# Kernel tuning notes

Hardware: AMD Instinct MI355X
Metric: run time of the kernel (lower is better)

## Reference

```python
"""One layer of a bidirectional hybrid encoder, applied to two request batches with the same weights.

Layer (macaron, pre-RMSNorm everywhere):
  x = x + 1/2 * SwiGLU_1(RMSNorm(x))
  h = RMSNorm(x)
  [qA|kA|vA|qB|kB|vB] = h @ w_in           (one combined input projection)
  branch A: grouped-query attention, QK-norm, 2-D axial rotary over the token grid
  branch B: differential attention (two softmax maps, learned lambda), QK-norm, partial rotary
  yA = oA @ w_o_a, yB = oB @ w_o_b           (each branch to D_MODEL)
  [gA|gB] = sigmoid(h @ w_branch_gate)       (per-channel gate per branch)
  x = x + (gA * yA + gB * yB) @ w_out
  x = x + 1/2 * SwiGLU_2(RMSNorm(x))
All attention is bidirectional (no mask), swept in 128-query blocks.

Inputs:  x_prompt (BATCH, SEQ, D_MODEL), x_sample (DEC_BATCH, DEC_SEQ, D_MODEL), weights.
Outputs: (y_prompt (BATCH, SEQ, D_MODEL), y_sample (DEC_BATCH, DEC_SEQ, D_MODEL)).
"""
import math
import jax, jax.numpy as jnp
from jax import lax
import numpy as np

D_MODEL = 1024
BATCH = 2
SEQ = 8192
DEPTH = 1
DEC_BATCH = 8
DEC_SEQ = 4096

HEAD_DIM = 64
A_HEADS = 8
A_KV_HEADS = 2
A_GROUP = A_HEADS // A_KV_HEADS
A_Q_W = A_HEADS * HEAD_DIM
A_KV_W = A_KV_HEADS * HEAD_DIM
A_OUT_W = A_Q_W
B_HEADS = 4
B_QK_W = B_HEADS * 2 * HEAD_DIM
B_V_DIM = 2 * HEAD_DIM
B_V_W = B_HEADS * B_V_DIM
IN_W = A_Q_W + 2 * A_KV_W + 2 * B_QK_W + B_V_W
D_FF = 2816
GRID_W = 64
AXIAL_THETA = 10000.0
ROPE_THETA = 500000.0
ROPE_DIM = HEAD_DIM // 4
Q_BLOCK = 128
RMS_EPS = 1e-6
SCALE = 1.0 / math.sqrt(HEAD_DIM)


def rms_norm(x, g):
    xf = x.astype(jnp.float32)
    y = xf * lax.rsqrt(jnp.mean(xf * xf, axis=-1, keepdims=True) + RMS_EPS)
    return (y * g.astype(jnp.float32)).astype(x.dtype)


def swiglu(h, w_gate, w_up, w_down):
    return (jax.nn.silu(h @ w_gate) * (h @ w_up)) @ w_down


def rotate(x, ang):
    m = ang.shape[-1]
    cos = jnp.cos(ang)[:, None, :]
    sin = jnp.sin(ang)[:, None, :]
    xf = x.astype(jnp.float32)
    x1, x2 = xf[..., :m], xf[..., m:]
    return jnp.concatenate([x1 * cos - x2 * sin, x2 * cos + x1 * sin], axis=-1).astype(x.dtype)


def axial_angles(seq_len):
    rows = seq_len // GRID_W
    row = jnp.repeat(jnp.arange(rows, dtype=jnp.float32), GRID_W)
    col = jnp.tile(jnp.arange(GRID_W, dtype=jnp.float32), rows)
    half = HEAD_DIM // 2
    inv = AXIAL_THETA ** (-jnp.arange(0, half, 2, dtype=jnp.float32) / half)
    return jnp.concatenate([row[:, None] * inv, col[:, None] * inv], axis=-1)


def partial_angles(seq_len):
    inv = ROPE_THETA ** (-jnp.arange(0, ROPE_DIM, 2, dtype=jnp.float32) / ROPE_DIM)
    pos = jnp.arange(seq_len, dtype=jnp.float32)
    return pos[:, None] * inv


def gqa_attention(q, k, v):
    bsz, seq_len = q.shape[0], q.shape[1]
    nb = seq_len // Q_BLOCK
    qb = q.reshape(bsz, nb, Q_BLOCK, A_KV_HEADS, A_GROUP, HEAD_DIM).transpose(1, 0, 2, 3, 4, 5)

    def block(qi):
        s = jnp.einsum('bqhgd,bkhd->bhgqk', qi, k).astype(jnp.float32) * SCALE
        p = jax.nn.softmax(s, axis=-1)
        return jnp.einsum('bhgqk,bkhd->bqhgd', p.astype(v.dtype), v)

    o = lax.map(block, qb)
    return o.transpose(1, 0, 2, 3, 4, 5).reshape(bsz, seq_len, A_OUT_W)


def diff_attention(q1, q2, k1, k2, v, lam):
    bsz, seq_len = q1.shape[0], q1.shape[1]
    nb = seq_len // Q_BLOCK

    def to_blocks(t):
        return t.reshape(bsz, nb, Q_BLOCK, B_HEADS, HEAD_DIM).transpose(1, 0, 2, 3, 4)

    def block(qs):
        a, b = qs
        s1 = jnp.einsum('bqhd,bkhd->bhqk', a, k1).astype(jnp.float32) * SCALE
        s2 = jnp.einsum('bqhd,bkhd->bhqk', b, k2).astype(jnp.float32) * SCALE
        p = jax.nn.softmax(s1, axis=-1) - lam * jax.nn.softmax(s2, axis=-1)
        return jnp.einsum('bhqk,bkhe->bqhe', p.astype(v.dtype), v)

    o = lax.map(block, (to_blocks(q1), to_blocks(q2)))
    return o.transpose(1, 0, 2, 3, 4).reshape(bsz, seq_len, B_HEADS, B_V_DIM)


def token_mix(h, w_in, w_branch_gate, a_q_norm, a_k_norm, b_q_norm, b_k_norm,
              b_lambda_q1, b_lambda_k1, b_lambda_q2, b_lambda_k2, b_out_norm,
              w_o_a, w_o_b, w_out, lam_init):
    bsz, seq_len, _ = h.shape
    proj = h @ w_in
    cuts = np.cumsum([A_Q_W, A_KV_W, A_KV_W, B_QK_W, B_QK_W]).tolist()
    qa, ka, va, qb, kb, vb = jnp.split(proj, cuts, axis=-1)

    ang_ax = axial_angles(seq_len)
    qa = rotate(rms_norm(qa.reshape(bsz, seq_len, A_HEADS, HEAD_DIM), a_q_norm), ang_ax)
    ka = rotate(rms_norm(ka.reshape(bsz, seq_len, A_KV_HEADS, HEAD_DIM), a_k_norm), ang_ax)
    va = va.reshape(bsz, seq_len, A_KV_HEADS, HEAD_DIM)
    oa = gqa_attention(qa, ka, va)

    ang_p = partial_angles(seq_len)

    def prep(t, g):
        t = rms_norm(t.reshape(bsz, seq_len, 2 * B_HEADS, HEAD_DIM), g)
        t = jnp.concatenate([rotate(t[..., :ROPE_DIM], ang_p), t[..., ROPE_DIM:]], axis=-1)
        t = t.reshape(bsz, seq_len, B_HEADS, 2, HEAD_DIM)
        return t[..., 0, :], t[..., 1, :]

    q1, q2 = prep(qb, b_q_norm)
    k1, k2 = prep(kb, b_k_norm)
    vb = vb.reshape(bsz, seq_len, B_HEADS, B_V_DIM)
    f32 = jnp.float32
    lam = (jnp.exp(jnp.sum(b_lambda_q1.astype(f32) * b_lambda_k1.astype(f32)))
           - jnp.exp(jnp.sum(b_lambda_q2.astype(f32) * b_lambda_k2.astype(f32))) + lam_init)
    ob = diff_attention(q1, q2, k1, k2, vb, lam)
    ob = (rms_norm(ob, b_out_norm) * (1.0 - lam_init)).reshape(bsz, seq_len, B_V_W)

    ya = oa @ w_o_a
    yb = ob @ w_o_b
    gates = jax.nn.sigmoid(h @ w_branch_gate)
    ga, gb = gates[..., :D_MODEL], gates[..., D_MODEL:]
    return (ga * ya + gb * yb) @ w_out


def run_trunk(x, ffn1_norm, ffn1_w_gate, ffn1_w_up, ffn1_w_down, mix_norm, w_in, w_branch_gate,
              a_q_norm, a_k_norm, b_q_norm, b_k_norm, b_lambda_q1, b_lambda_k1, b_lambda_q2,
              b_lambda_k2, b_out_norm, w_o_a, w_o_b, w_out,
              ffn2_norm, ffn2_w_gate, ffn2_w_up, ffn2_w_down):
    for l in range(DEPTH):
        lam_init = 0.8 - 0.6 * math.exp(-0.3 * l)
        x = x + 0.5 * swiglu(rms_norm(x, ffn1_norm[l]), ffn1_w_gate[l], ffn1_w_up[l], ffn1_w_down[l])
        h = rms_norm(x, mix_norm[l])
        x = x + token_mix(h, w_in[l], w_branch_gate[l], a_q_norm[l], a_k_norm[l], b_q_norm[l],
                          b_k_norm[l], b_lambda_q1[l], b_lambda_k1[l], b_lambda_q2[l],
                          b_lambda_k2[l], b_out_norm[l], w_o_a[l], w_o_b[l], w_out[l], lam_init)
        x = x + 0.5 * swiglu(rms_norm(x, ffn2_norm[l]), ffn2_w_gate[l], ffn2_w_up[l], ffn2_w_down[l])
    return x


def setup_inputs(seed: int = 0) -> dict:
    key = jax.random.key(seed)
    ks = jax.random.split(key, 32)
    f32 = jnp.float32

    def w(k, fan_in, fan_out):
        return jax.random.normal(k, (DEPTH, fan_in, fan_out), f32) * fan_in ** -0.5

    def gain(k, n):
        return 1.0 + 0.02 * jax.random.normal(k, (DEPTH, n), f32)

    def small(k, n):
        return 0.1 * jax.random.normal(k, (DEPTH, n), f32)

    return {
        "x_prompt": jax.random.normal(ks[0], (BATCH, SEQ, D_MODEL), f32),
        "x_sample": jax.random.normal(ks[1], (DEC_BATCH, DEC_SEQ, D_MODEL), f32),
        "ffn1_norm": gain(ks[2], D_MODEL),
        "ffn1_w_gate": w(ks[3], D_MODEL, D_FF),
        "ffn1_w_up": w(ks[4], D_MODEL, D_FF),
        "ffn1_w_down": w(ks[5], D_FF, D_MODEL),
        "mix_norm": gain(ks[6], D_MODEL),
        "w_in": w(ks[7], D_MODEL, IN_W),
        "w_branch_gate": w(ks[8], D_MODEL, 2 * D_MODEL),
        "a_q_norm": gain(ks[9], HEAD_DIM),
        "a_k_norm": gain(ks[10], HEAD_DIM),
        "b_q_norm": gain(ks[11], HEAD_DIM),
        "b_k_norm": gain(ks[12], HEAD_DIM),
        "b_lambda_q1": small(ks[13], HEAD_DIM),
        "b_lambda_k1": small(ks[14], HEAD_DIM),
        "b_lambda_q2": small(ks[15], HEAD_DIM),
        "b_lambda_k2": small(ks[16], HEAD_DIM),
        "b_out_norm": gain(ks[17], B_V_DIM),
        "w_o_a": w(ks[18], A_OUT_W, D_MODEL),
        "w_o_b": w(ks[19], B_V_W, D_MODEL),
        "w_out": w(ks[20], D_MODEL, D_MODEL),
        "ffn2_norm": gain(ks[21], D_MODEL),
        "ffn2_w_gate": w(ks[22], D_MODEL, D_FF),
        "ffn2_w_up": w(ks[23], D_MODEL, D_FF),
        "ffn2_w_down": w(ks[24], D_FF, D_MODEL),
    }


def reference(x_prompt, x_sample, ffn1_norm, ffn1_w_gate, ffn1_w_up, ffn1_w_down, mix_norm, w_in,
              w_branch_gate, a_q_norm, a_k_norm, b_q_norm, b_k_norm, b_lambda_q1, b_lambda_k1,
              b_lambda_q2, b_lambda_k2, b_out_norm, w_o_a, w_o_b, w_out,
              ffn2_norm, ffn2_w_gate, ffn2_w_up, ffn2_w_down):
    y_prompt = run_trunk(x_prompt, ffn1_norm, ffn1_w_gate, ffn1_w_up, ffn1_w_down, mix_norm, w_in,
                         w_branch_gate, a_q_norm, a_k_norm, b_q_norm, b_k_norm, b_lambda_q1,
                         b_lambda_k1, b_lambda_q2, b_lambda_k2, b_out_norm, w_o_a, w_o_b, w_out,
                         ffn2_norm, ffn2_w_gate, ffn2_w_up, ffn2_w_down)
    y_sample = run_trunk(x_sample, ffn1_norm, ffn1_w_gate, ffn1_w_up, ffn1_w_down, mix_norm, w_in,
                         w_branch_gate, a_q_norm, a_k_norm, b_q_norm, b_k_norm, b_lambda_q1,
                         b_lambda_k1, b_lambda_q2, b_lambda_k2, b_out_norm, w_o_a, w_o_b, w_out,
                         ffn2_norm, ffn2_w_gate, ffn2_w_up, ffn2_w_down)
    return (y_prompt, y_sample)
```

## Files before the change

### kernel.hip

```cpp
#include <hip/hip_runtime.h>
#include <hip/hip_cooperative_groups.h>
#include <hip/hip_bf16.h>
#include <cstdio>
#include <cstdint>
#include <cmath>
namespace cg = cooperative_groups;

constexpr int DM = 1024, DFF = 2816;
constexpr int M_P = 2 * 8192, M_S = 8 * 4096, MROWS = M_P + M_S;
constexpr int QOP = 1024;
constexpr int KVP = 1280;
constexpr float RMS_EPS = 1e-6f;
constexpr float LAM_INIT = 0.2f;

namespace pg8 {
#define PG8_LAS __attribute__((address_space(3)))
typedef unsigned short bf16_t;
typedef short bf16x8 __attribute__((ext_vector_type(8)));
typedef float f32x4 __attribute__((ext_vector_type(4)));
typedef unsigned u32x4 __attribute__((ext_vector_type(4)));
typedef unsigned u32x2 __attribute__((ext_vector_type(2)));
constexpr int BM = 256, BK = 64, HALF = 128, HTB = HALF * BK * 2, STAGE_BYTES = 8 * HTB, NXCD = 8, WGM = 8;

__host__ __device__ __forceinline__ int lds_byte(int r, int c) { const int st = (r >> 4) * 2 + (c >> 5), rr = r & 15, cc = c & 31, ob = rr * 64 + cc * 2; return st * 1024 + (ob ^ (((ob >> 9) & 1) << 5)); }
__host__ __device__ __forceinline__ void stage_rc(int b, int& R, int& C) { const int st = b / 1024, sb = b % 1024, swz = sb ^ (((sb >> 9) & 1) << 5); R = (st >> 1) * 16 + swz / 64; C = (st & 1) * 32 + (swz % 64) / 2; }
__host__ __device__ __forceinline__ int perm32(int rho) { const int n = rho >> 4, i = rho & 15; return 8 * (i >> 2) + 4 * n + (i & 3); }

struct Unit { int pm, pn; };
struct Gemm { const bf16_t* A; const bf16_t* Bt; int M, N, K, lda; };

struct StaticOrder {
    int nM, nN, nwg, G, c;
    __host__ __device__ void init(int M, int N, int G_, int c_) { nM = M / BM; nN = N / BM; nwg = nM * nN; G = G_; c = c_; }
    __host__ __device__ bool next(int i, Unit& u) const {
        const long L = (long)i * G + c; if (L >= nwg) return false;
        int wgid = (int)L; { const int q = nwg / NXCD, r = nwg % NXCD, xcd = wgid % NXCD, off = wgid / NXCD; wgid = (xcd < r ? xcd * (q + 1) : r * (q + 1) + (xcd - r) * q) + off; }
        const int nig = WGM * nN, gid = wgid / nig, fm = gid * WGM, gsz = (nM - fm) < WGM ? (nM - fm) : WGM;
        u.pm = fm + ((wgid % nig) % gsz); u.pn = (wgid % nig) / gsz; return true;
    }
};

__device__ __forceinline__ unsigned cvt_pk_bf16(float lo, float hi) { unsigned r; asm volatile("v_cvt_pk_bf16_f32 %0, %1, %2" : "=v"(r) : "v"(lo), "v"(hi)); return r; }
__device__ __forceinline__ float bf_lo(unsigned w) { return __uint_as_float(w << 16); }
__device__ __forceinline__ float bf_hi(unsigned w) { return __uint_as_float(w & 0xffff0000u); }
__device__ __forceinline__ float sigmoidf_(float v) { return __builtin_amdgcn_rcpf(1.0f + __builtin_amdgcn_exp2f(-1.4426950408889634f * v)); }
__device__ __forceinline__ float rstd_of(const float* ssq, int row) {
    const f32x4* p = (const f32x4*)ssq + row; const f32x4 s = (p[0] + p[MROWS]) + (p[2 * MROWS] + p[3 * MROWS]);
    return 1.0f / sqrtf(((s[0] + s[1]) + (s[2] + s[3])) * (1.0f / 1024.0f) + RMS_EPS); }


struct EpiSwiGLU {
    bf16_t* H; const float* ssq;
    __device__ __forceinline__ void operator()(const f32x4 (&acc)[2][2][4][2], const Unit& u, int wr, int wc, int fr, int fq) const {
        const int row0 = u.pm * BM + wr * 64 + fr, colh = u.pn * 128 + wc * 32 + 8 * fq;
#pragma unroll
        for (int ai = 0; ai < 2; ++ai)
#pragma unroll
            for (int m = 0; m < 4; ++m) {
                const int row = row0 + ai * HALF + m * 16;
                const float rs = ssq ? rstd_of(ssq, row) : 1.0f;
                float h[8];
#pragma unroll
// ... 92 lines not shown
                *(u32x4*)(base + (size_t)row * pitch) = w0; *(u32x4*)(base + (size_t)row * pitch + 32) = w1;
            }
    }
};
struct EpiGate {
    bf16_t* G; const float* ssq;
    __device__ __forceinline__ void operator()(const f32x4 (&acc)[2][2][4][2], const Unit& u, int wr, int wc, int fr, int fq) const {
        const int row0 = u.pm * BM + wr * 64 + fr;
        bf16_t* base = G + u.pn * BM + wc * 32 + 8 * fq;
#pragma unroll
        for (int ai = 0; ai < 2; ++ai)
#pragma unroll
            for (int m = 0; m < 4; ++m) {
                const int row = row0 + ai * HALF + m * 16;
                const float rs = rstd_of(ssq, row);
#pragma unroll
                for (int bj = 0; bj < 2; ++bj) {
                    float v[8];
#pragma unroll
                    for (int n = 0; n < 2; ++n)
#pragma unroll
                        for (int e = 0; e < 4; ++e) v[n * 4 + e] = acc[ai][bj][m][n][e] * rs;
                    u32x4 w; w.x = cvt_pk_bf16(v[0], v[1]); w.y = cvt_pk_bf16(v[2], v[3]); w.z = cvt_pk_bf16(v[4], v[5]); w.w = cvt_pk_bf16(v[6], v[7]);
                    *(u32x4*)(base + (size_t)row * 2048 + bj * HALF) = w;
                }
            }
    }
};
struct EpiMerge {
    const bf16_t* G; bf16_t* T;
    __device__ __forceinline__ void operator()(const f32x4 (&acc)[2][2][4][2], const Unit& u, int wr, int wc, int fr, int fq) const {
        const int row0 = u.pm * BM + wr * 64 + fr;
        const bf16_t* gb_ = G + u.pn * BM + wc * 32 + 8 * fq;
        bf16_t* tb = T + u.pn * 128 + wc * 32 + 8 * fq;
#pragma unroll
        for (int ai = 0; ai < 2; ++ai)
#pragma unroll
            for (int m = 0; m < 4; ++m) {
                const int row = row0 + ai * HALF + m * 16;
                const u32x4 ga = *(const u32x4*)(gb_ + (size_t)row * 2048), gb = *(const u32x4*)(gb_ + (size_t)row * 2048 + HALF);
                const f32x4 a0 = acc[ai][0][m][0], a1 = acc[ai][0][m][1], b0 = acc[ai][1][m][0], b1 = acc[ai][1][m][1];
                float t[8];
                t[0] = sigmoidf_(bf_lo(ga.x)) * a0[0] + sigmoidf_(bf_lo(gb.x)) * b0[0]; t[1] = sigmoidf_(bf_hi(ga.x)) * a0[1] + sigmoidf_(bf_hi(gb.x)) * b0[1];
                t[2] = sigmoidf_(bf_lo(ga.y)) * a0[2] + sigmoidf_(bf_lo(gb.y)) * b0[2]; t[3] = sigmoidf_(bf_hi(ga.y)) * a0[3] + sigmoidf_(bf_hi(gb.y)) * b0[3];
                t[4] = sigmoidf_(bf_lo(ga.z)) * a1[0] + sigmoidf_(bf_lo(gb.z)) * b1[0]; t[5] = sigmoidf_(bf_hi(ga.z)) * a1[1] + sigmoidf_(bf_hi(gb.z)) * b1[1];
                t[6] = sigmoidf_(bf_lo(ga.w)) * a1[2] + sigmoidf_(bf_lo(gb.w)) * b1[2]; t[7] = sigmoidf_(bf_hi(ga.w)) * a1[3] + sigmoidf_(bf_hi(gb.w)) * b1[3];
                u32x4 w; w.x = cvt_pk_bf16(t[0], t[1]); w.y = cvt_pk_bf16(t[2], t[3]); w.z = cvt_pk_bf16(t[4], t[5]); w.w = cvt_pk_bf16(t[6], t[7]);
                *(u32x4*)(tb + (size_t)row * DM) = w;
            }
    }
};

template <class Epi, bool ALIGN_EPI = true, bool BLOCKDIAG = false>
__device__ __forceinline__ void gemm_phase(PG8_LAS unsigned char* lds, const Gemm g, const StaticOrder& S, const Epi& E) {
    int tid_ = threadIdx.x; asm volatile("" : "+v"(tid_));
    const int tid = tid_, wid = __builtin_amdgcn_readfirstlane(tid >> 6), lane = tid & 63, wr = wid >> 2, wc = wid & 3, fr = lane & 15, fq = lane >> 4;
    const int K = g.K, nt = K / BK;
    unsigned voffA[2], voffB[2];
#pragma unroll
    for (int i = 0; i < 2; ++i) { int R, C; stage_rc(tid * 16 + i * 8192, R, C); const int Rb = (R & ~31) + perm32(R & 31);
        voffA[i] = (unsigned)(R * g.lda + C) * 2u; voffB[i] = (unsigned)(Rb * K + C) * 2u; }
    const size_t kstep = (size_t)(BK * 2);
    const size_t hstepA = (size_t)HALF * g.lda * 2, tstepA = 2 * hstepA;
    const size_t hstepB = (size_t)HALF * K * 2, tstepB = 2 * hstepB;
    const unsigned ldsw = (unsigned)wid * 1024u;
    const int aoff = lds_byte(wr * 64 + fr, fq * 8), boff = lds_byte(wc * 32 + fr, fq * 8);
#define PG8_SA(b, h) (((b) * 2 + (h)) * HTB)
#define PG8_SB(b, h) ((4 + (b) * 2 + (h)) * HTB)
#define PG8_STAGE(bufoff, gbase, voff) do { _Pragma("unroll") for (int _i = 0; _i < 2; ++_i) \
        __builtin_amdgcn_global_load_lds((const unsigned*)((const char*)(gbase) + (voff)[_i]), (PG8_LAS unsigned*)(lds + (bufoff) + ldsw + _i * 8192), 16, 0, 0); } while (0)
#define PG8_LDA(dst, b, h) do { _Pragma("unroll") for (int m = 0; m < 4; ++m) _Pragma("unroll") for (int k = 0; k < 2; ++k) dst[m][k] = *(const PG8_LAS bf16x8*)(lds + PG8_SA(b, h) + aoff + m * 2048 + k * 1024); } while (0)
#define PG8_LDB(dst, b, h) do { _Pragma("unroll") for (int n = 0; n < 2; ++n) _Pragma("unroll") for (int k = 0; k < 2; ++k) dst[n][k] = *(const PG8_LAS bf16x8*)(lds + PG8_SB(b, h) + boff + n * 2048 + k * 1024); } while (0)
#define PG8_MMA(ai, bj, At, Bt) do { __builtin_amdgcn_s_setprio(1); _Pragma("unroll") for (int m = 0; m < 4; ++m) _Pragma("unroll") for (int n = 0; n < 2; ++n) _Pragma("unroll") for (int k = 0; k < 2; ++k) \
        acc[ai][bj][m][n] = __builtin_amdgcn_mfma_f32_16x16x32_bf16(Bt[n][k], At[m][k], acc[ai][bj][m][n], 0, 0, 0); __builtin_amdgcn_s_setprio(0); } while (0)
#define PG8_WAIT_V(n) asm volatile("s_waitcnt vmcnt(" #n ")" ::: "memory")
#define PG8_WAIT_L(n) asm volatile("s_waitcnt lgkmcnt(" #n ")" ::: "memory")
#define PG8_BAR __builtin_amdgcn_s_barrier()
#define PG8_SCHED __builtin_amdgcn_sched_barrier(0)
#define PG8_MM2(ai, SEL) do { if constexpr ((SEL) != 1) { PG8_MMA(ai, 0, At, B0); } if constexpr ((SEL) != 0) { PG8_MMA(ai, 1, At, B1); } } while (0)
#define PG8_LDB2(b, SEL) do { if constexpr ((SEL) != 1) { PG8_LDB(B0, b, 0); } if constexpr ((SEL) != 0) { PG8_LDB(B1, b, 1); } } while (0)
#define PG8_KLOOP(T0, T1, SEL) for (int t = (T0); t < (T1); t += 2) { \
            const bool last = (t == nt - 2); \
            const char* a1 = cA + (size_t)(t + 1) * kstep; \
            const char* a2 = last ? nA : cA + (size_t)(t + 2) * kstep; const char* b2 = last ? nB : cB + (size_t)(t + 2) * kstep; \
            const char* a3 = a2 + kstep; const char* b3 = b2 + kstep; \
            PG8_LDB2(0, SEL); PG8_SCHED; PG8_LDA(At, 0, 0); PG8_STAGE(PG8_SA(1, 1), a1 + hstepA, voffA); \
            PG8_WAIT_V(8); PG8_WAIT_L(0); PG8_BAR; PG8_MM2(0, SEL); PG8_BAR; PG8_SCHED; \
            PG8_LDA(At, 0, 1); PG8_STAGE(PG8_SB(0, 0), b2, voffB); PG8_STAGE(PG8_SB(0, 1), b2 + hstepB, voffB); PG8_STAGE(PG8_SA(0, 0), a2, voffA); \
            PG8_WAIT_V(8); PG8_WAIT_L(0); PG8_BAR; PG8_MM2(1, SEL); PG8_BAR; PG8_SCHED; \
            PG8_LDB2(1, SEL); PG8_SCHED; PG8_LDA(At, 1, 0); PG8_STAGE(PG8_SA(0, 1), a2 + hstepA, voffA); \
            PG8_WAIT_V(8); PG8_WAIT_L(0); PG8_BAR; PG8_MM2(0, SEL); PG8_BAR; PG8_SCHED; \
            PG8_LDA(At, 1, 1); PG8_STAGE(PG8_SB(1, 0), b3, voffB); PG8_STAGE(PG8_SB(1, 1), b3 + hstepB, voffB); PG8_STAGE(PG8_SA(1, 0), a3, voffA); \
            PG8_WAIT_V(8); PG8_WAIT_L(0); PG8_BAR; PG8_MM2(1, SEL); PG8_BAR; PG8_SCHED; \
 \
        }
    Unit cur, nxt; int ui = 0;
    if (!S.next(0, cur)) return;
    f32x4 acc[2][2][4][2];
#pragma unroll
    for (int a = 0; a < 2; ++a)
#pragma unroll
        for (int b = 0; b < 2; ++b)
#pragma unroll
            for (int m = 0; m < 4; ++m)
#pragma unroll
                for (int n = 0; n < 2; ++n) acc[a][b][m][n] = (f32x4){0.f, 0.f, 0.f, 0.f};
    bf16x8 At[4][2], B0[2][2], B1[2][2];
    const char* cA = (const char*)g.A + (size_t)cur.pm * tstepA; const char* cB = (const char*)g.Bt + (size_t)cur.pn * tstepB;
    PG8_STAGE(PG8_SB(0, 0), cB, voffB); PG8_STAGE(PG8_SB(0, 1), cB + hstepB, voffB); PG8_STAGE(PG8_SA(0, 0), cA, voffA); PG8_STAGE(PG8_SA(0, 1), cA + hstepA, voffA);
    if (wr == 1) PG8_BAR;
    PG8_WAIT_V(2); PG8_BAR;
    PG8_STAGE(PG8_SB(1, 0), cB + kstep, voffB); PG8_STAGE(PG8_SA(1, 0), cA + kstep, voffA); PG8_STAGE(PG8_SB(1, 1), cB + hstepB + kstep, voffB);
    PG8_WAIT_V(6); PG8_BAR;
    for (;;) {
        const bool has_next = S.next(ui + 1, nxt);
        const char* nA = has_next ? (const char*)g.A + (size_t)nxt.pm * tstepA : cA; const char* nB = has_next ? (const char*)g.Bt + (size_t)nxt.pn * tstepB : cB;
        if constexpr (BLOCKDIAG) { PG8_KLOOP(0, nt / 2, 0) PG8_KLOOP(nt / 2, nt, 1) } else { PG8_KLOOP(0, nt, 2) }
// ... 91 lines not shown
    #define PK(k) (bf16x8){lo[k][0],lo[k][1],lo[k][2],lo[k][3],hi[k][0],hi[k][1],hi[k][2],hi[k][3]}
    o[d0]=__builtin_amdgcn_mfma_f32_32x32x16_bf16(pa0,PK(0),o[d0],0,0,0);
    o[d0]=__builtin_amdgcn_mfma_f32_32x32x16_bf16(pa1,PK(1),o[d0],0,0,0);
    o[d0]=__builtin_amdgcn_mfma_f32_32x32x16_bf16(pa2,PK(2),o[d0],0,0,0);
    o[d0]=__builtin_amdgcn_mfma_f32_32x32x16_bf16(pa3,PK(3),o[d0],0,0,0);
    #undef PK
  }
}

template<int THRL,int VM,bool NOMAX> __device__ __forceinline__ void attn_unit(const bf16*Qb,const bf16*__restrict__ Kh,const bf16*__restrict__ Vh,bf16*Ob,const int NT,const int sp,float*wscr,char*shm){
  int tid_=threadIdx.x; asm volatile("":"+v"(tid_));
  const int tid=tid_,lane=tid&63,r32=lane&31,hi=lane>>5; const int wid=__builtin_amdgcn_readfirstlane(tid>>6);
  const bf16*Qw=Qb+(long)(wid*QBLK)*QOP;
  const unsigned lds0=(unsigned)(uintptr_t)shm;
  constexpr int LDS_WS_=LDS_V+3*VM*SLOTB, LDS_OST_=LDS_WS_+NW*64*4;
  float*wsf=(float*)(shm+LDS_WS_)+wid*64;
  const bf16*ksrc=Kh+(long)lane*KVP+wid*8;
  const bf16*vsrc=Vh+(long)(16*(wid&3)+(lane>>2))*KVP+(wid>>2)*32+(lane&3)*8;
  const unsigned kdst=lds0+LDS_K+wid*1024, vdst=lds0+LDS_V+wid*1024;
  #define DMA_K(t,slot) glds16(ksrc+(long)(t)*KVBLK*KVP,(unsigned)__builtin_amdgcn_readfirstlane(kdst+(slot)))
  #define DMA_V(t,slot) do{ glds16(vsrc+(long)(t)*KVBLK*KVP,(unsigned)__builtin_amdgcn_readfirstlane(vdst+VM*(slot))); if constexpr(VM==2) glds16(vsrc+64+(long)(t)*KVBLK*KVP,(unsigned)__builtin_amdgcn_readfirstlane(vdst+VM*(slot)+8192)); }while(0)
  const int vb0=(int)(lds0+LDS_V)+((lane>>4)&1)*32+(lane&3)*8+(4*hi+((lane&15)>>2))*64;
  const char*Kbase=shm+LDS_K; bf16x8 kf[8];
  const lds_cptr shm3=(lds_cptr)shm; const lds_cptr kp0=shm3+LDS_K+hi*1024+r32*16; const lds_cptr vp0=shm3+LDS_V+((lane>>4)&1)*32+(lane&3)*8+(4*hi+((lane&15)>>2))*64;
  if(wid>=4)__builtin_amdgcn_s_setprio(1);
  DMA_K(0,0);DMA_V(0,0);DMA_K(1,SLOTB);
  bf16x8 qr[4];
  #pragma unroll
  for(int d0=0;d0<4;++d0)qr[d0]=*reinterpret_cast<const bf16x8*>(&Qw[(long)r32*QOP+d0*16+hi*8]);
  const lds_cptr qpk=shm3+LDS_OST_+wid*4096+lane*16;
  if constexpr(VM==2){
    #pragma unroll
    for(int d0=0;d0<4;++d0)*(__attribute__((address_space(3))) bf16x8*)(const_cast<__attribute__((address_space(3))) char*>(qpk)+d0*1024)=qr[d0]; }
  constexpr int NO=(VM==1)?3:4;
  const bf16x8 ones8={16256,16256,16256,16256,16256,16256,16256,16256};
  float mhat=0.f,l_reg=0.f;f32x16 o[NO];
  #pragma unroll
  for(int d_=0;d_<NO;++d_)o[d_]=f32x16{};
 f32x16 negm=f32x16{}; if constexpr(VM==1){asm volatile("":"+v"(negm));}
  bool resc=false;
  #define START(P0,P1) do{ resc=false; if constexpr(!NOMAX) { const float rm=rowmax(P0,P1); const float dl=rm; mhat=fadd_s(mhat,dl); \
      _Pragma("unroll") for(int r=0;r<16;++r){P0[r]=fsub_s(P0[r],dl);P1[r]=fsub_s(P1[r],dl);} \
      if constexpr(VM==1){ _Pragma("unroll") for(int r=0;r<16;++r)negm[r]=-mhat; asm volatile("":"+v"(negm)); } } \
    _Pragma("unroll") for(int r=0;r<16;++r)P0[r]=__builtin_amdgcn_exp2f(P0[r]); }while(0)
  #define RESC() do{ if(!NOMAX&&resc){ asm volatile("s_waitcnt lgkmcnt(0)":::"memory"); \
      _Pragma("unroll") for(int d_=0;d_<NO;++d_) _Pragma("unroll") for(int r=0;r<16;++r)o[d_][r]*=wsf[crow(r,hi)]; } }while(0)
  f32x16 pA0,pA1,pB0,pB1;
  int sl_prev=0,sl_cur=0,sl_next=SLOTB;
  #define ROT() do{sl_prev=sl_cur;sl_cur=sl_next;sl_next=(sl_next==(NSLOT-1)*SLOTB)?0:sl_next+SLOTB;}while(0)
  DMA_K(2,2*SLOTB);
  WAIT_BAR(3);
  qkt(pA0,pA1,Kbase,qr,negm,r32,hi);asm volatile("s_nop 15\n\ts_nop 7":"+v"(pA0),"+v"(pA1));
  START(pA0,pA1);
  _Pragma("unroll") for(int r=0;r<16;++r)pA1[r]=__builtin_amdgcn_exp2f(pA1[r]);
  WAIT_BAR(0);
  DMA_K(3,0);DMA_V(1,SLOTB);
  ROT();
  kload8(kf,kp0+sl_cur);
  if constexpr(VM==2){WAIT_BAR(3);}else{WAIT_BAR(2);}
  s16x4 vlo[8],vhi[8]; u32x4 pw0,pw1,pw2,pw3;
  #define PKW(P,B) cvtpk_s(P[B],P[B+1])
  #define PAF(k) __builtin_bit_cast(bf16x8,pw##k)
  #define VFR(i) (bf16x8){vlo[i][0],vlo[i][1],vlo[i][2],vlo[i][3],vhi[i][0],vhi[i][1],vhi[i][2],vhi[i][3]}
  #define PIN(x) asm volatile("":"+v"(x))
  #define MX3(a,b,c) __builtin_fmaxf(__builtin_fmaxf((a),(b)),(c))
  #define GAPA(MF,A0,A1,A2,A3,W0,W1,PW) do{ MF; if constexpr(VM==2){ sacc+=A0; sacc+=A1; sacc+=A2; sacc+=A3; PIN(sacc); } W0; W1; PIN(PW); SBAR(); }while(0)
  #define EX(v) __builtin_amdgcn_exp2f(v)
  #define GAPB(MF,X,B,Y,D,KF) do{ MF; if constexpr(VM==2){ vlo[KF]=vtr(vp_+8192+(((KF)>>2)*4096+((KF)&3)*1024)); vhi[KF]=vtr(vp_+8192+(((KF)>>2)*4096+((KF)&3)*1024+512)); if constexpr(NOMAX){ Y[D]=EX(Y[D]); Y[D+1]=EX(Y[D+1]); } else { Y[D]=EX(Y[D]-mhat); Y[D+1]=EX(Y[D+1]-mhat); } PIN(Y); } else { X[B]=EX(X[B]); X[B+1]=EX(X[B+1]); X[B+2]=EX(X[B+2]); X[B+3]=EX(X[B+3]); PIN(X); } SBAR(); }while(0)
  #define VRD(i) do{ vlo[i]=vtr(vp_+(((i)>>2)*4096+((i)&3)*1024)); vhi[i]=vtr(vp_+(((i)>>2)*4096+((i)&3)*1024+512)); }while(0)
  #define KRD(G,j) do{ if(G){ kload2(kf,kp0+sl_next,j); SBAR(); } }while(0)
  #define QR(i) (VM==2? *(const __attribute__((address_space(3))) bf16x8*)(qpk+(i)*1024) : qr[i])
  #define CINIT ((VM==2||NOMAX)?f32x16{}:negm)
  #define STEP(C0,C1,P0,P1,t,GK,GV,GL) do{ SBAR(); \
    const lds_cptr vp_=vp0+VM*sl_prev; \
    VRD(0); SBAR(); float sacc=(VM==2)?(P0[0]+P0[1]):0.f; \
    GAPA(C0=__builtin_amdgcn_mfma_f32_32x32x16_bf16(kf[0],QR(0),CINIT,0,0,0), P0[2],P0[3],P0[4],P0[5],     pw0[0]=PKW(P0,0), pw0[1]=PKW(P0,2), pw0); \
    VRD(4); SBAR(); GAPA(C1=__builtin_amdgcn_mfma_f32_32x32x16_bf16(kf[1],QR(0),CINIT,0,0,0), P0[6],P0[7],P0[8],P0[9],     pw0[2]=PKW(P0,4), pw0[3]=PKW(P0,6), pw0); \
    VRD(1); SBAR(); GAPA(C0=__builtin_amdgcn_mfma_f32_32x32x16_bf16(kf[2],QR(1),C0,0,0,0),   P0[10],P0[11],P0[12],P0[13], pw1[0]=PKW(P0,8), pw1[1]=PKW(P0,10), pw1); \
    VRD(5); SBAR(); GAPA(C1=__builtin_amdgcn_mfma_f32_32x32x16_bf16(kf[3],QR(1),C1,0,0,0),   P0[14],P0[15],P1[0],P1[1],   pw1[2]=PKW(P0,12),pw1[3]=PKW(P0,14), pw1); \
    VRD(2); SBAR(); GAPA(C0=__builtin_amdgcn_mfma_f32_32x32x16_bf16(kf[4],QR(2),C0,0,0,0),   P1[2],P1[3],P1[4],P1[5],     pw2[0]=PKW(P1,0), pw2[1]=PKW(P1,2), pw2); \
    VRD(6); SBAR(); GAPA(C1=__builtin_amdgcn_mfma_f32_32x32x16_bf16(kf[5],QR(2),C1,0,0,0),   P1[6],P1[7],P1[8],P1[9],     pw2[2]=PKW(P1,4), pw2[3]=PKW(P1,6), pw2); \
    VRD(3); SBAR(); GAPA(C0=__builtin_amdgcn_mfma_f32_32x32x16_bf16(kf[6],QR(3),C0,0,0,0),   P1[10],P1[11],P1[12],P1[13], pw3[0]=PKW(P1,8), pw3[1]=PKW(P1,10), pw3); \
    VRD(7); SBAR(); GAPA(C1=__builtin_amdgcn_mfma_f32_32x32x16_bf16(kf[7],QR(3),C1,0,0,0),   P1[14],P1[15],0.f,0.f,       pw3[2]=PKW(P1,12),pw3[3]=PKW(P1,14), pw3); \
    if constexpr(VM==2) l_reg+=sacc; \
    if(GK){DMA_K((t)+3,sl_cur);} if(GV){DMA_V((t)+1,sl_next);} \
    if constexpr(!NOMAX) { float a=MX3(C0[0],C0[1],C1[0]),b=MX3(C0[2],C0[3],C1[1]); a=MX3(a,C1[2],C1[3]); \
      _Pragma("unroll") for(int r=4;r<16;r+=4){a=MX3(a,C0[r],C0[r+1]);b=MX3(b,C0[r+2],C0[r+3]);a=MX3(a,C1[r],C1[r+1]);b=MX3(b,C1[r+2],C1[r+3]);} \
      float rm=__builtin_fmaxf(a,b); { auto rr=__builtin_amdgcn_permlane32_swap(__float_as_uint(rm),__float_as_uint(rm),false,false); rm=__builtin_fmaxf(__uint_as_float(rr[0]),__uint_as_float(rr[1])); } \
      resc=false; if constexpr(VM==2) rm-=mhat; \
      if(__builtin_expect(__any(rm>(float)THRL),0)){ const float dl=__builtin_fmaxf(rm,0.f); mhat+=dl; \
        if constexpr(VM==1){ _Pragma("unroll") for(int r=0;r<16;++r){C0[r]-=dl;C1[r]-=dl;} \
        _Pragma("unroll") for(int r=0;r<16;++r)negm[r]=-mhat; asm volatile("":"+v"(negm)); } \
        const float f=__builtin_amdgcn_exp2f(-dl); l_reg*=f; if(hi==0)wsf[r32]=f; resc=true; } } \
    SBAR(); \
    GAPB(o[0]=__builtin_amdgcn_mfma_f32_32x32x16_bf16(PAF(0),VFR(0),o[0],0,0,0), C0,0, C0,0, 0); \
    GAPB(o[1]=__builtin_amdgcn_mfma_f32_32x32x16_bf16(PAF(0),VFR(4),o[1],0,0,0), C0,4, C0,2, 4); \
    KRD(GL,0); GAPB(o[0]=__builtin_amdgcn_mfma_f32_32x32x16_bf16(PAF(1),VFR(1),o[0],0,0,0), C0,8, C0,4, 1); \
    KRD(GL,1); GAPB(o[1]=__builtin_amdgcn_mfma_f32_32x32x16_bf16(PAF(1),VFR(5),o[1],0,0,0), C0,12, C0,6, 5); \
    KRD(GL,2); GAPB(o[0]=__builtin_amdgcn_mfma_f32_32x32x16_bf16(PAF(2),VFR(2),o[0],0,0,0), C1,0, C0,8, 2); \
    KRD(GL,3); GAPB(o[1]=__builtin_amdgcn_mfma_f32_32x32x16_bf16(PAF(2),VFR(6),o[1],0,0,0), C1,4, C0,10, 6); \
    GAPB(o[0]=__builtin_amdgcn_mfma_f32_32x32x16_bf16(PAF(3),VFR(3),o[0],0,0,0), C1,8, C0,12, 3); \
    GAPB(o[1]=__builtin_amdgcn_mfma_f32_32x32x16_bf16(PAF(3),VFR(7),o[1],0,0,0), C1,12, C0,14, 7); \
    if constexpr(VM==1){ o[2]=__builtin_amdgcn_mfma_f32_32x32x16_bf16(PAF(0),ones8,o[2],0,0,0); o[2]=__builtin_amdgcn_mfma_f32_32x32x16_bf16(PAF(1),ones8,o[2],0,0,0); \
      o[2]=__builtin_amdgcn_mfma_f32_32x32x16_bf16(PAF(2),ones8,o[2],0,0,0); o[2]=__builtin_amdgcn_mfma_f32_32x32x16_bf16(PAF(3),ones8,o[2],0,0,0); SBAR(); } \
    if constexpr(VM==2){ \
      o[2]=__builtin_amdgcn_mfma_f32_32x32x16_bf16(PAF(0),VFR(0),o[2],0,0,0); C1[0]=EX(C1[0]-(NOMAX?0.f:mhat)); C1[1]=EX(C1[1]-(NOMAX?0.f:mhat)); PIN(C1); SBAR(); \
      o[3]=__builtin_amdgcn_mfma_f32_32x32x16_bf16(PAF(0),VFR(4),o[3],0,0,0); C1[2]=EX(C1[2]-(NOMAX?0.f:mhat)); C1[3]=EX(C1[3]-(NOMAX?0.f:mhat)); PIN(C1); SBAR(); \
      o[2]=__builtin_amdgcn_mfma_f32_32x32x16_bf16(PAF(1),VFR(1),o[2],0,0,0); C1[4]=EX(C1[4]-(NOMAX?0.f:mhat)); C1[5]=EX(C1[5]-(NOMAX?0.f:mhat)); PIN(C1); SBAR(); \
      o[3]=__builtin_amdgcn_mfma_f32_32x32x16_bf16(PAF(1),VFR(5),o[3],0,0,0); C1[6]=EX(C1[6]-(NOMAX?0.f:mhat)); C1[7]=EX(C1[7]-(NOMAX?0.f:mhat)); PIN(C1); SBAR(); \
      o[2]=__builtin_amdgcn_mfma_f32_32x32x16_bf16(PAF(2),VFR(2),o[2],0,0,0); C1[8]=EX(C1[8]-(NOMAX?0.f:mhat)); C1[9]=EX(C1[9]-(NOMAX?0.f:mhat)); PIN(C1); SBAR(); \
      o[3]=__builtin_amdgcn_mfma_f32_32x32x16_bf16(PAF(2),VFR(6),o[3],0,0,0); C1[10]=EX(C1[10]-(NOMAX?0.f:mhat)); C1[11]=EX(C1[11]-(NOMAX?0.f:mhat)); PIN(C1); SBAR(); \
      o[2]=__builtin_amdgcn_mfma_f32_32x32x16_bf16(PAF(3),VFR(3),o[2],0,0,0); C1[12]=EX(C1[12]-(NOMAX?0.f:mhat)); C1[13]=EX(C1[13]-(NOMAX?0.f:mhat)); PIN(C1); SBAR(); \
      o[3]=__builtin_amdgcn_mfma_f32_32x32x16_bf16(PAF(3),VFR(7),o[3],0,0,0); C1[14]=EX(C1[14]-(NOMAX?0.f:mhat)); C1[15]=EX(C1[15]-(NOMAX?0.f:mhat)); PIN(C1); SBAR(); SBAR(); } \
    }while(0)
  int t=1;
  for(;t+5<NT;t+=2){
    STEP(pB0,pB1,pA0,pA1,t,true,true,true);     if constexpr(VM==2){WAIT_BAR(3);}else{WAIT_BAR(2);} RESC(); ROT();
    STEP(pA0,pA1,pB0,pB1,t+1,true,true,true);   if constexpr(VM==2){WAIT_BAR(3);}else{WAIT_BAR(2);} RESC(); ROT();
  }
  #define ENDW(tt) do{ if((tt)+3<NT){ if constexpr(VM==2){WAIT_BAR(3);}else{WAIT_BAR(2);} } else if((tt)+2<NT){ if constexpr(VM==2){WAIT_BAR(2);}else{WAIT_BAR(1);} } else {WAIT_BAR(0);} }while(0)
  for(;t+1<NT;t+=2){
    STEP(pB0,pB1,pA0,pA1,t,(t+3<NT),(t+1<NT),(t+1<NT));       ENDW(t);   RESC(); ROT();
    STEP(pA0,pA1,pB0,pB1,t+1,(t+4<NT),(t+2<NT),(t+2<NT));     ENDW(t+1); RESC(); ROT();
  }
  STEP(pB0,pB1,pA0,pA1,NT-1,false,false,false); RESC();
  { if constexpr(VM==2){ float sacc=pB0[0]+pB0[1]; _Pragma("unroll") for(int r=2;r<16;++r)sacc+=pB0[r]; _Pragma("unroll") for(int r=0;r<16;++r)sacc+=pB1[r]; l_reg+=sacc; }
    pw0=(u32x4){PKW(pB0,0),PKW(pB0,2),PKW(pB0,4),PKW(pB0,6)};pw1=(u32x4){PKW(pB0,8),PKW(pB0,10),PKW(pB0,12),PKW(pB0,14)};pw2=(u32x4){PKW(pB1,0),PKW(pB1,2),PKW(pB1,4),PKW(pB1,6)};pw3=(u32x4){PKW(pB1,8),PKW(pB1,10),PKW(pB1,12),PKW(pB1,14)};
    SBAR(); pv(o,vb0+VM*sl_cur,PAF(0),PAF(1),PAF(2),PAF(3)); if constexpr(VM==2) pv(o+2,vb0+VM*sl_cur+8192,PAF(0),PAF(1),PAF(2),PAF(3));
    if constexpr(VM==1){ o[2]=__builtin_amdgcn_mfma_f32_32x32x16_bf16(PAF(0),ones8,o[2],0,0,0); o[2]=__builtin_amdgcn_mfma_f32_32x32x16_bf16(PAF(1),ones8,o[2],0,0,0); o[2]=__builtin_amdgcn_mfma_f32_32x32x16_bf16(PAF(2),ones8,o[2],0,0,0); o[2]=__builtin_amdgcn_mfma_f32_32x32x16_bf16(PAF(3),ones8,o[2],0,0,0); } }
  #undef PKW
  #undef PAF
  #undef VFR
  #undef PIN
  #undef MX3
  #undef GAPA
  #undef GAPB
  #undef EX
  #undef VRD
  #undef KRD
  #undef STEP
  #undef ENDW
  {auto rr=__builtin_amdgcn_permlane32_swap(__float_as_uint(l_reg),__float_as_uint(l_reg),false,false);l_reg=__uint_as_float(rr[0])+__uint_as_float(rr[1]);}
  if(hi==0)wsf[32+r32]=l_reg;asm volatile("s_waitcnt lgkmcnt(0)":::"memory");
  float rli[16];
  #pragma unroll
  for(int r=0;r<16;++r)rli[r]=__builtin_amdgcn_rcpf((VM==1)?o[2][r]:wsf[32+crow(r,hi)]);
  bf16*Ow=Ob+(long)(wid*QBLK)*QOP;
  bf16*stg=(bf16*)(shm+LDS_OST_)+wid*2048;
  if(sp<0){
    #pragma unroll
    for(int r=0;r<16;++r){const int orow=crow(r,hi);
      #pragma unroll
      for(int d0=0;d0<2;++d0)stg[orow*64+d0*32+r32]=__float2bfloat16(o[d0][r]*rli[r]);}
    asm volatile("s_waitcnt lgkmcnt(0)":::"memory");
    #pragma unroll
    for(int i=0;i<4;++i){const int row=i*8+(lane>>3),ch=lane&7; const u32x4 v=*(const u32x4*)(stg+row*64+ch*8); *(u32x4*)(Ow+(long)row*QOP+ch*8)=v;}
  } else {
    int lane_l=threadIdx.x&63; asm volatile("":"+v"(lane_l));
    float*sc=wscr+sp*2048+lane_l;
    #pragma unroll
    for(int d0=0;d0<2;++d0)
      #pragma unroll
      for(int r=0;r<16;++r)sc[(d0*16+r)*64]=o[d0][r]*rli[r];
    if constexpr(VM==2){ float*sc2=sc+4096;
      #pragma unroll
      for(int d0=0;d0<2;++d0)
        #pragma unroll
        for(int r=0;r<16;++r)sc2[(d0*16+r)*64]=o[2+d0][r]*rli[r]; }
  }
  __builtin_amdgcn_s_setprio(0);
  asm volatile("s_waitcnt vmcnt(0) lgkmcnt(0)\n\ts_barrier":::"memory");
  #undef DMA_K
  #undef DMA_V
  #undef START
  #undef RESC
  #undef ROT
}
__device__ __forceinline__ void b_combine(const float*wscr,const float lam,const float*gout,bf16*Ob,char*shm){
  int tid_=threadIdx.x; asm volatile("":"+v"(tid_));
// ... 294 lines not shown
        pg8::EpiRes<1, true> E{xp, xs, out, XN, args.in[6], ssq1};
        pg8::gemm_phase<pg8::EpiRes<1, true>>(ldsl, g, S, E);
    }
    XSYNC();
    {
        pg8::Gemm g{XN, WIN, MROWS, 2304, DM, DM}; pg8::StaticOrder S; S.init(MROWS, 2304, G, bx);
        pg8::EpiInProjPrep E{QO, KV, ssq1, (const float*)rope, args.in[9], args.in[10], args.in[11], args.in[12]};
        pg8::gemm_phase<pg8::EpiInProjPrep>(ldsl, g, S, E);
    }
    XSYNC();
    {
        PHASE_IDS();
        float lam;
        { const float a = args.in[13][lane] * args.in[14][lane], b = args.in[15][lane] * args.in[16][lane];
          lam = expf(wave_sum(a)) - expf(wave_sum(b)) + LAM_INIT; }
        float* wscr = (float*)(ws + WS_ASCR) + ((size_t)bx * NWAVES + wave) * 8192;
        const attn_body::bf16* QOa = (const attn_body::bf16*)QO; const attn_body::bf16* KVa = (const attn_body::bf16*)KV;
        const float* gout = args.in[17];
        char* shm = (char*)lds;
        bool nomax; {
          float ga = fabsf(args.in[9][lane]), gk = fabsf(args.in[10][lane]), gb = fabsf(args.in[11][lane]), gl = fabsf(args.in[12][lane]);
#pragma unroll
          for (int o_ = 1; o_ < 64; o_ <<= 1) { ga = fmaxf(ga, __shfl_xor(ga, o_)); gk = fmaxf(gk, __shfl_xor(gk, o_)); gb = fmaxf(gb, __shfl_xor(gb, o_)); gl = fmaxf(gl, __shfl_xor(gl, o_)); }
          const float bnd = 64.0f * attn_body::C2 * fmaxf(ga * gk, gb * gl) * 1.02f;
          nomax = __builtin_amdgcn_readfirstlane((int)(bnd <= 40.0f)) != 0; }
        if (nomax) { ATT_UNITS(true); } else { ATT_UNITS(false); }
    }
    XSYNC();
    {
        pg8::Gemm g{XN, WG, MROWS, 2048, DM, DM}; pg8::StaticOrder S; S.init(MROWS, 2048, G, bx);
        pg8::EpiGate E{GB, ssq1};
        pg8::gemm_phase<pg8::EpiGate>(ldsl, g, S, E);
    }
    XSYNC();
    {
        pg8::Gemm g{QO, WAB, MROWS, 2048, DM, QOP}; pg8::StaticOrder S; S.init(MROWS, 2048, G, bx);
        pg8::EpiMerge E{GB, TB};
        pg8::gemm_phase<pg8::EpiMerge, true, true>(ldsl, g, S, E);
    }
    XSYNC();
    {
        pg8::Gemm g{TB, WOUT, MROWS, DM, DM, DM}; pg8::StaticOrder S; S.init(MROWS, DM, G, bx);
        pg8::EpiRes<2, true> E{out, out + (size_t)M_P * DM, out, XN3, args.in[21], ssq2};
        pg8::gemm_phase<pg8::EpiRes<2, true>>(ldsl, g, S, E);
    }
    XSYNC();
    {
        pg8::Gemm g{XN3, W2GU, MROWS, 2 * DFF, DM, DM}; pg8::StaticOrder S; S.init(MROWS, 2 * DFF, G, bx);
        pg8::EpiSwiGLU E{HB, ssq2};
        pg8::gemm_phase<pg8::EpiSwiGLU>(ldsl, g, S, E);
    }
    XSYNC();
    {
        pg8::Gemm g{HB, W2D, MROWS, DM, DFF, DFF}; pg8::StaticOrder S; S.init(MROWS, DM, G, bx);
        pg8::EpiRes<1, false> E{out, out + (size_t)M_P * DM, out, nullptr, nullptr, nullptr};
        pg8::gemm_phase<pg8::EpiRes<1, false>>(ldsl, g, S, E);
    }
#undef ws
#undef xp
#undef xs
#undef out
#undef ssq1
#undef ssq2
#undef rope
#undef W1GU
#undef W1D
#undef WIN
#undef WG
#undef WAB
#undef WOUT
#undef W2GU
#undef W2D
#undef XN
#undef TB
#undef QO
// ... 27 lines not shown
```

Baseline: 4.071 ms.

## Drop grid sync before branch merge and compute attention row sums on VALU

```diff
diff --git a/kernel.hip b/kernel.hip
--- a/kernel.hip
+++ b/kernel.hip
@@ -27,7 +27,7 @@
 __host__ __device__ __forceinline__ int perm32(int rho) { const int n = rho >> 4, i = rho & 15; return 8 * (i >> 2) + 4 * n + (i & 3); }
 
 struct Unit { int pm, pn; };
-struct Gemm { const bf16_t* A; const bf16_t* Bt; int M, N, K, lda; };
+struct Gemm { const bf16_t* A; const bf16_t* Bt; int M, N, K, lda; int kpairA = 256; };
 
 struct StaticOrder {
     int nM, nN, nwg, G, c;
@@ -186,7 +186,7 @@
     __device__ __forceinline__ void operator()(const f32x4 (&acc)[2][2][4][2], const Unit& u, int wr, int wc, int fr, int fq) const {
         const int row0 = u.pm * BM + wr * 64 + fr;
         const bf16_t* gb_ = G + u.pn * BM + wc * 32 + 8 * fq;
-        bf16_t* tb = T + u.pn * 128 + wc * 32 + 8 * fq;
+        bf16_t* tb = T + u.pn * BM + wc * 32 + 8 * fq;
 #pragma unroll
         for (int ai = 0; ai < 2; ++ai)
 #pragma unroll
@@ -200,7 +200,7 @@
                 t[4] = sigmoidf_(bf_lo(ga.z)) * a1[0] + sigmoidf_(bf_lo(gb.z)) * b1[0]; t[5] = sigmoidf_(bf_hi(ga.z)) * a1[1] + sigmoidf_(bf_hi(gb.z)) * b1[1];
                 t[6] = sigmoidf_(bf_lo(ga.w)) * a1[2] + sigmoidf_(bf_lo(gb.w)) * b1[2]; t[7] = sigmoidf_(bf_hi(ga.w)) * a1[3] + sigmoidf_(bf_hi(gb.w)) * b1[3];
                 u32x4 w; w.x = cvt_pk_bf16(t[0], t[1]); w.y = cvt_pk_bf16(t[2], t[3]); w.z = cvt_pk_bf16(t[4], t[5]); w.w = cvt_pk_bf16(t[6], t[7]);
-                *(u32x4*)(tb + (size_t)row * DM) = w;
+                *(u32x4*)(tb + (size_t)row * 2048) = w;
             }
     }
 };
@@ -235,8 +235,8 @@
 #define PG8_LDB2(b, SEL) do { if constexpr ((SEL) != 1) { PG8_LDB(B0, b, 0); } if constexpr ((SEL) != 0) { PG8_LDB(B1, b, 1); } } while (0)
 #define PG8_KLOOP(T0, T1, SEL) for (int t = (T0); t < (T1); t += 2) { \
             const bool last = (t == nt - 2); \
-            const char* a1 = cA + (size_t)(t + 1) * kstep; \
-            const char* a2 = last ? nA : cA + (size_t)(t + 2) * kstep; const char* b2 = last ? nB : cB + (size_t)(t + 2) * kstep; \
+            const char* a1 = cA + (size_t)(t >> 1) * g.kpairA + kstep; \
+            const char* a2 = last ? nA : cA + (size_t)((t >> 1) + 1) * g.kpairA; const char* b2 = last ? nB : cB + (size_t)(t + 2) * kstep; \
             const char* a3 = a2 + kstep; const char* b3 = b2 + kstep; \
             PG8_LDB2(0, SEL); PG8_SCHED; PG8_LDA(At, 0, 0); PG8_STAGE(PG8_SA(1, 1), a1 + hstepA, voffA); \
             PG8_WAIT_V(8); PG8_WAIT_L(0); PG8_BAR; PG8_MM2(0, SEL); PG8_BAR; PG8_SCHED; \
@@ -394,11 +394,9 @@
   if constexpr(VM==2){
     #pragma unroll
     for(int d0=0;d0<4;++d0)*(__attribute__((address_space(3))) bf16x8*)(const_cast<__attribute__((address_space(3))) char*>(qpk)+d0*1024)=qr[d0]; }
-  constexpr int NO=(VM==1)?3:4;
-  const bf16x8 ones8={16256,16256,16256,16256,16256,16256,16256,16256};
-  float mhat=0.f,l_reg=0.f;f32x16 o[NO];
-  #pragma unroll
-  for(int d_=0;d_<NO;++d_)o[d_]=f32x16{};
+  float mhat=0.f,l_reg=0.f;f32x16 o[2*VM];
+  #pragma unroll
+  for(int d_=0;d_<2*VM;++d_)o[d_]=f32x16{};
  f32x16 negm=f32x16{}; if constexpr(VM==1){asm volatile("":"+v"(negm));}
   bool resc=false;
   #define START(P0,P1) do{ resc=false; if constexpr(!NOMAX) { const float rm=rowmax(P0,P1); const float dl=rm; mhat=fadd_s(mhat,dl); \
@@ -406,7 +404,7 @@
       if constexpr(VM==1){ _Pragma("unroll") for(int r=0;r<16;++r)negm[r]=-mhat; asm volatile("":"+v"(negm)); } } \
     _Pragma("unroll") for(int r=0;r<16;++r)P0[r]=__builtin_amdgcn_exp2f(P0[r]); }while(0)
   #define RESC() do{ if(!NOMAX&&resc){ asm volatile("s_waitcnt lgkmcnt(0)":::"memory"); \
-      _Pragma("unroll") for(int d_=0;d_<NO;++d_) _Pragma("unroll") for(int r=0;r<16;++r)o[d_][r]*=wsf[crow(r,hi)]; } }while(0)
+      _Pragma("unroll") for(int d_=0;d_<2*VM;++d_) _Pragma("unroll") for(int r=0;r<16;++r)o[d_][r]*=wsf[crow(r,hi)]; } }while(0)
   f32x16 pA0,pA1,pB0,pB1;
   int sl_prev=0,sl_cur=0,sl_next=SLOTB;
   #define ROT() do{sl_prev=sl_cur;sl_cur=sl_next;sl_next=(sl_next==(NSLOT-1)*SLOTB)?0:sl_next+SLOTB;}while(0)
@@ -426,7 +424,7 @@
   #define VFR(i) (bf16x8){vlo[i][0],vlo[i][1],vlo[i][2],vlo[i][3],vhi[i][0],vhi[i][1],vhi[i][2],vhi[i][3]}
   #define PIN(x) asm volatile("":"+v"(x))
   #define MX3(a,b,c) __builtin_fmaxf(__builtin_fmaxf((a),(b)),(c))
-  #define GAPA(MF,A0,A1,A2,A3,W0,W1,PW) do{ MF; if constexpr(VM==2){ sacc+=A0; sacc+=A1; sacc+=A2; sacc+=A3; PIN(sacc); } W0; W1; PIN(PW); SBAR(); }while(0)
+  #define GAPA(MF,A0,A1,A2,A3,W0,W1,PW) do{ MF; sacc+=A0; sacc+=A1; sacc+=A2; sacc+=A3; PIN(sacc); W0; W1; PIN(PW); SBAR(); }while(0)
   #define EX(v) __builtin_amdgcn_exp2f(v)
   #define GAPB(MF,X,B,Y,D,KF) do{ MF; if constexpr(VM==2){ vlo[KF]=vtr(vp_+8192+(((KF)>>2)*4096+((KF)&3)*1024)); vhi[KF]=vtr(vp_+8192+(((KF)>>2)*4096+((KF)&3)*1024+512)); if constexpr(NOMAX){ Y[D]=EX(Y[D]); Y[D+1]=EX(Y[D+1]); } else { Y[D]=EX(Y[D]-mhat); Y[D+1]=EX(Y[D+1]-mhat); } PIN(Y); } else { X[B]=EX(X[B]); X[B+1]=EX(X[B+1]); X[B+2]=EX(X[B+2]); X[B+3]=EX(X[B+3]); PIN(X); } SBAR(); }while(0)
   #define VRD(i) do{ vlo[i]=vtr(vp_+(((i)>>2)*4096+((i)&3)*1024)); vhi[i]=vtr(vp_+(((i)>>2)*4096+((i)&3)*1024+512)); }while(0)
@@ -435,7 +433,7 @@
   #define CINIT ((VM==2||NOMAX)?f32x16{}:negm)
   #define STEP(C0,C1,P0,P1,t,GK,GV,GL) do{ SBAR(); \
     const lds_cptr vp_=vp0+VM*sl_prev; \
-    VRD(0); SBAR(); float sacc=(VM==2)?(P0[0]+P0[1]):0.f; \
+    VRD(0); SBAR(); float sacc=(P0[0]+P0[1]); \
     GAPA(C0=__builtin_amdgcn_mfma_f32_32x32x16_bf16(kf[0],QR(0),CINIT,0,0,0), P0[2],P0[3],P0[4],P0[5],     pw0[0]=PKW(P0,0), pw0[1]=PKW(P0,2), pw0); \
     VRD(4); SBAR(); GAPA(C1=__builtin_amdgcn_mfma_f32_32x32x16_bf16(kf[1],QR(0),CINIT,0,0,0), P0[6],P0[7],P0[8],P0[9],     pw0[2]=PKW(P0,4), pw0[3]=PKW(P0,6), pw0); \
     VRD(1); SBAR(); GAPA(C0=__builtin_amdgcn_mfma_f32_32x32x16_bf16(kf[2],QR(1),C0,0,0,0),   P0[10],P0[11],P0[12],P0[13], pw1[0]=PKW(P0,8), pw1[1]=PKW(P0,10), pw1); \
@@ -444,7 +442,7 @@
     VRD(6); SBAR(); GAPA(C1=__builtin_amdgcn_mfma_f32_32x32x16_bf16(kf[5],QR(2),C1,0,0,0),   P1[6],P1[7],P1[8],P1[9],     pw2[2]=PKW(P1,4), pw2[3]=PKW(P1,6), pw2); \
     VRD(3); SBAR(); GAPA(C0=__builtin_amdgcn_mfma_f32_32x32x16_bf16(kf[6],QR(3),C0,0,0,0),   P1[10],P1[11],P1[12],P1[13], pw3[0]=PKW(P1,8), pw3[1]=PKW(P1,10), pw3); \
     VRD(7); SBAR(); GAPA(C1=__builtin_amdgcn_mfma_f32_32x32x16_bf16(kf[7],QR(3),C1,0,0,0),   P1[14],P1[15],0.f,0.f,       pw3[2]=PKW(P1,12),pw3[3]=PKW(P1,14), pw3); \
-    if constexpr(VM==2) l_reg+=sacc; \
+    l_reg+=sacc; \
     if(GK){DMA_K((t)+3,sl_cur);} if(GV){DMA_V((t)+1,sl_next);} \
     if constexpr(!NOMAX) { float a=MX3(C0[0],C0[1],C1[0]),b=MX3(C0[2],C0[3],C1[1]); a=MX3(a,C1[2],C1[3]); \
       _Pragma("unroll") for(int r=4;r<16;r+=4){a=MX3(a,C0[r],C0[r+1]);b=MX3(b,C0[r+2],C0[r+3]);a=MX3(a,C1[r],C1[r+1]);b=MX3(b,C1[r+2],C1[r+3]);} \
@@ -463,8 +461,6 @@
     KRD(GL,3); GAPB(o[1]=__builtin_amdgcn_mfma_f32_32x32x16_bf16(PAF(2),VFR(6),o[1],0,0,0), C1,4, C0,10, 6); \
     GAPB(o[0]=__builtin_amdgcn_mfma_f32_32x32x16_bf16(PAF(3),VFR(3),o[0],0,0,0), C1,8, C0,12, 3); \
     GAPB(o[1]=__builtin_amdgcn_mfma_f32_32x32x16_bf16(PAF(3),VFR(7),o[1],0,0,0), C1,12, C0,14, 7); \
-    if constexpr(VM==1){ o[2]=__builtin_amdgcn_mfma_f32_32x32x16_bf16(PAF(0),ones8,o[2],0,0,0); o[2]=__builtin_amdgcn_mfma_f32_32x32x16_bf16(PAF(1),ones8,o[2],0,0,0); \
-      o[2]=__builtin_amdgcn_mfma_f32_32x32x16_bf16(PAF(2),ones8,o[2],0,0,0); o[2]=__builtin_amdgcn_mfma_f32_32x32x16_bf16(PAF(3),ones8,o[2],0,0,0); SBAR(); } \
     if constexpr(VM==2){ \
       o[2]=__builtin_amdgcn_mfma_f32_32x32x16_bf16(PAF(0),VFR(0),o[2],0,0,0); C1[0]=EX(C1[0]-(NOMAX?0.f:mhat)); C1[1]=EX(C1[1]-(NOMAX?0.f:mhat)); PIN(C1); SBAR(); \
       o[3]=__builtin_amdgcn_mfma_f32_32x32x16_bf16(PAF(0),VFR(4),o[3],0,0,0); C1[2]=EX(C1[2]-(NOMAX?0.f:mhat)); C1[3]=EX(C1[3]-(NOMAX?0.f:mhat)); PIN(C1); SBAR(); \
@@ -486,10 +482,9 @@
     STEP(pA0,pA1,pB0,pB1,t+1,(t+4<NT),(t+2<NT),(t+2<NT));     ENDW(t+1); RESC(); ROT();
   }
   STEP(pB0,pB1,pA0,pA1,NT-1,false,false,false); RESC();
-  { if constexpr(VM==2){ float sacc=pB0[0]+pB0[1]; _Pragma("unroll") for(int r=2;r<16;++r)sacc+=pB0[r]; _Pragma("unroll") for(int r=0;r<16;++r)sacc+=pB1[r]; l_reg+=sacc; }
+  { float sacc=pB0[0]+pB0[1]; _Pragma("unroll") for(int r=2;r<16;++r)sacc+=pB0[r]; _Pragma("unroll") for(int r=0;r<16;++r)sacc+=pB1[r]; l_reg+=sacc;
     pw0=(u32x4){PKW(pB0,0),PKW(pB0,2),PKW(pB0,4),PKW(pB0,6)};pw1=(u32x4){PKW(pB0,8),PKW(pB0,10),PKW(pB0,12),PKW(pB0,14)};pw2=(u32x4){PKW(pB1,0),PKW(pB1,2),PKW(pB1,4),PKW(pB1,6)};pw3=(u32x4){PKW(pB1,8),PKW(pB1,10),PKW(pB1,12),PKW(pB1,14)};
-    SBAR(); pv(o,vb0+VM*sl_cur,PAF(0),PAF(1),PAF(2),PAF(3)); if constexpr(VM==2) pv(o+2,vb0+VM*sl_cur+8192,PAF(0),PAF(1),PAF(2),PAF(3));
-    if constexpr(VM==1){ o[2]=__builtin_amdgcn_mfma_f32_32x32x16_bf16(PAF(0),ones8,o[2],0,0,0); o[2]=__builtin_amdgcn_mfma_f32_32x32x16_bf16(PAF(1),ones8,o[2],0,0,0); o[2]=__builtin_amdgcn_mfma_f32_32x32x16_bf16(PAF(2),ones8,o[2],0,0,0); o[2]=__builtin_amdgcn_mfma_f32_32x32x16_bf16(PAF(3),ones8,o[2],0,0,0); } }
+    SBAR(); pv(o,vb0+VM*sl_cur,PAF(0),PAF(1),PAF(2),PAF(3)); if constexpr(VM==2) pv(o+2,vb0+VM*sl_cur+8192,PAF(0),PAF(1),PAF(2),PAF(3)); }
   #undef PKW
   #undef PAF
   #undef VFR
@@ -506,7 +501,7 @@
   if(hi==0)wsf[32+r32]=l_reg;asm volatile("s_waitcnt lgkmcnt(0)":::"memory");
   float rli[16];
   #pragma unroll
-  for(int r=0;r<16;++r)rli[r]=__builtin_amdgcn_rcpf((VM==1)?o[2][r]:wsf[32+crow(r,hi)]);
+  for(int r=0;r<16;++r)rli[r]=__builtin_amdgcn_rcpf(wsf[32+crow(r,hi)]);
   bf16*Ow=Ob+(long)(wid*QBLK)*QOP;
   bf16*stg=(bf16*)(shm+LDS_OST_)+wid*2048;
   if(sp<0){
@@ -867,15 +862,14 @@
         pg8::EpiGate E{GB, ssq1};
         pg8::gemm_phase<pg8::EpiGate>(ldsl, g, S, E);
     }
+    {
+        pg8::Gemm g{QO, WAB, MROWS, 2048, DM, QOP}; pg8::StaticOrder S; S.init(MROWS, 2048, G, bx);
+        pg8::EpiMerge E{GB, GB};
+        pg8::gemm_phase<pg8::EpiMerge, true, true>(ldsl, g, S, E);
+    }
     XSYNC();
     {
-        pg8::Gemm g{QO, WAB, MROWS, 2048, DM, QOP}; pg8::StaticOrder S; S.init(MROWS, 2048, G, bx);
-        pg8::EpiMerge E{GB, TB};
-        pg8::gemm_phase<pg8::EpiMerge, true, true>(ldsl, g, S, E);
-    }
-    XSYNC();
-    {
-        pg8::Gemm g{TB, WOUT, MROWS, DM, DM, DM}; pg8::StaticOrder S; S.init(MROWS, DM, G, bx);
+        pg8::Gemm g{GB, WOUT, MROWS, DM, DM, 2048, 512}; pg8::StaticOrder S; S.init(MROWS, DM, G, bx);
         pg8::EpiRes<2, true> E{out, out + (size_t)M_P * DM, out, XN3, args.in[21], ssq2};
         pg8::gemm_phase<pg8::EpiRes<2, true>>(ldsl, g, S, E);
     }
```

Result: faster. 3.959 ms (-2.8%).
